# Optimization experiments

Hardware: AMD Instinct MI355X
Metric: run time of the kernel (lower is better)

The kernel has to match this reference:

```python
"""Two layers of a hybrid diffusion / flow-matching backbone over latent tokens.

Each layer is a single adaLN-modulated mixer sub-layer built from parallel head groups
(Hymba-style). The pre-RMSNormed input goes through ONE combined input projection whose
columns are partitioned into
  * head group A: chunked spatial-gating MLP (gMLP SGU over 128-token chunks, bidirectional,
    one 128x128 position-mixing matrix per channel group) + its SiLU gate path,
  * head group B: grouped-query softmax attention with per-head QK RMSNorm and 2-D axial
    rotary positions over the latent grid (row = t // GRID_W, col = t % GRID_W),
    swept in 128-query blocks, + its SiLU gate path.
Both gated branch outputs are concatenated and mapped by ONE output projection, then added
to the residual stream through the adaLN gate.

Context tokens are an un-noised prefix of the same trunk: same weights, modulated by c_ctx,
reading only context tokens; latent queries attend in one softmax to all latent keys plus
all context keys; the chunk MLP treats context and latent as separate sequences.

Inputs:  x (BATCH, SEQ, D_MODEL), c (BATCH, D_MODEL), ctx (BATCH, CTX_LEN, D_MODEL),
         c_ctx (D_MODEL,), plus per-layer parameters stacked over DEPTH.
Output:  latent stream (BATCH, SEQ, D_MODEL).
"""
import jax, jax.numpy as jnp
from jax import lax

D_MODEL = 2048
BATCH = 4
SEQ = 4096
DEPTH = 2

GRID_W = 64
CTX_LEN = 256
D_MIX = D_MODEL
SGU_WIDTH = D_MIX // 2
SGU_GROUPS = 8
SGU_GROUP_DIM = SGU_WIDTH // SGU_GROUPS
CHUNK = 128
ATTN_WIDTH = D_MIX - SGU_WIDTH
HEAD_DIM = 128
N_Q_HEADS = ATTN_WIDTH // HEAD_DIM
N_KV_HEADS = 2
KV_WIDTH = N_KV_HEADS * HEAD_DIM
Q_BLOCK = 128
ROPE_THETA = 10000.0
EPS = 1e-6
SPLIT_POINTS = (
    SGU_WIDTH,
    2 * SGU_WIDTH,
    3 * SGU_WIDTH,
    3 * SGU_WIDTH + ATTN_WIDTH,
    3 * SGU_WIDTH + ATTN_WIDTH + KV_WIDTH,
    3 * SGU_WIDTH + ATTN_WIDTH + 2 * KV_WIDTH,
)
KV_START = SPLIT_POINTS[3]
KV_END = SPLIT_POINTS[5]
D_IN = SPLIT_POINTS[5] + ATTN_WIDTH


def rms_norm(x, w):
    xf = x.astype(jnp.float32)
    y = xf * lax.rsqrt(jnp.mean(xf * xf, axis=-1, keepdims=True) + EPS)
    return (y * w.astype(jnp.float32)).astype(x.dtype)


def modulation(cond, w_mod, b_mod):
    m = jax.nn.silu(cond) @ w_mod + b_mod
    m = m.reshape(-1, 1, 3 * D_MODEL)
    return jnp.split(m, 3, axis=-1)


def axial_rope_tables(n_tokens, dtype):
    rows = n_tokens // GRID_W
    row_id = jnp.broadcast_to(jnp.arange(rows)[:, None], (rows, GRID_W)).reshape(-1)
    col_id = jnp.broadcast_to(jnp.arange(GRID_W)[None, :], (rows, GRID_W)).reshape(-1)
    axis_dim = HEAD_DIM // 2
    inv_freq = ROPE_THETA ** (-jnp.arange(0, axis_dim, 2, dtype=jnp.float32) / axis_dim)
    ang_r = row_id.astype(jnp.float32)[:, None] * inv_freq[None, :]
    ang_c = col_id.astype(jnp.float32)[:, None] * inv_freq[None, :]
    ang = jnp.concatenate([ang_r, ang_r, ang_c, ang_c], axis=-1)
    return jnp.cos(ang).astype(dtype), jnp.sin(ang).astype(dtype)


def _rotate_half(t):
    t1, t2 = jnp.split(t, 2, axis=-1)
    return jnp.concatenate([-t2, t1], axis=-1)


def apply_axial_rope(x, cos, sin):
    x_r, x_c = jnp.split(x, 2, axis=-1)
    rot = jnp.concatenate([_rotate_half(x_r), _rotate_half(x_c)], axis=-1)
    return x * cos + rot * sin


def split_heads(t, n_heads):
    b, n, _ = t.shape
    return t.reshape(b, n, n_heads, HEAD_DIM).transpose(0, 2, 1, 3)


def merge_heads(t):
    b, h, n, d = t.shape
    return t.transpose(0, 2, 1, 3).reshape(b, n, h * d)


def kv_heads(k, v, k_norm_w):
    return rms_norm(split_heads(k, N_KV_HEADS), k_norm_w), split_heads(v, N_KV_HEADS)


def blocked_gqa(q, k, v):
    b, hq, nq, d = q.shape
    rep = hq // N_KV_HEADS
    qb = q.reshape(b, N_KV_HEADS, rep, nq // Q_BLOCK, Q_BLOCK, d)
    qb = jnp.moveaxis(qb, 3, 0)
    scale = HEAD_DIM ** -0.5

    def one_block(q_blk):
        s = jnp.einsum('bgrqd,bgkd->bgrqk', q_blk, k, preferred_element_type=jnp.float32) * scale
        p = jax.nn.softmax(s, axis=-1).astype(v.dtype)
        return jnp.einsum('bgrqk,bgkd->bgrqd', p, v)

    o = lax.map(one_block, qb)
    return jnp.moveaxis(o, 0, 3).reshape(b, hq, nq, d)


def chunk_sgu(u, v, w_sgu, b_sgu, v_norm_w):
    b, n, _ = u.shape
    u = jax.nn.gelu(u)
    v = jax.nn.gelu(v).reshape(b, n // CHUNK, CHUNK, SGU_GROUPS, SGU_GROUP_DIM)
    v = rms_norm(v, v_norm_w)
    s = jnp.einsum('gpq,bcqgd->bcpgd', w_sgu, v) + b_sgu.T[:, :, None]
    return u * s.reshape(b, n, SGU_WIDTH)


def setup_inputs(seed: int = 0) -> dict:
    key = jax.random.key(seed)
    ks = jax.random.split(key, 16)
    f32 = jnp.float32
    nrm = lambda k, shape: jax.random.normal(k, shape, f32)
    return {
        "x": nrm(ks[0], (BATCH, SEQ, D_MODEL)),
        "c": nrm(ks[1], (BATCH, D_MODEL)),
        "ctx": nrm(ks[2], (BATCH, CTX_LEN, D_MODEL)),
        "c_ctx": nrm(ks[3], (D_MODEL,)),
        "norm_w": 1.0 + 0.02 * nrm(ks[4], (DEPTH, D_MODEL)),
        "w_mod": 0.5 * D_MODEL ** -0.5 * nrm(ks[5], (DEPTH, D_MODEL, 3 * D_MODEL)),
        "b_mod": 0.01 * nrm(ks[6], (DEPTH, 3 * D_MODEL)),
        "w_in": D_MODEL ** -0.5 * nrm(ks[7], (DEPTH, D_MODEL, D_IN)),
        "w_sgu": CHUNK ** -0.5 * nrm(ks[8], (DEPTH, SGU_GROUPS, CHUNK, CHUNK)),
        "b_sgu": 1.0 + 0.02 * nrm(ks[9], (DEPTH, SGU_GROUPS, CHUNK)),
        "v_norm_w": 1.0 + 0.02 * nrm(ks[10], (DEPTH, SGU_GROUPS, SGU_GROUP_DIM)),
        "q_norm_w": 1.0 + 0.02 * nrm(ks[11], (DEPTH, HEAD_DIM)),
        "k_norm_w": 1.0 + 0.02 * nrm(ks[12], (DEPTH, HEAD_DIM)),
        "w_out": D_MIX ** -0.5 * nrm(ks[13], (DEPTH, D_MIX, D_MODEL)),
    }


def reference(x, c, ctx, c_ctx, norm_w, w_mod, b_mod, w_in, w_sgu, b_sgu, v_norm_w,
              q_norm_w, k_norm_w, w_out):
    n_lat = x.shape[1]
    cos, sin = axial_rope_tables(n_lat, x.dtype)
    xc = ctx
    for layer in range(DEPTH):
        last = layer == DEPTH - 1
        shift, scale, gate = modulation(c, w_mod[layer], b_mod[layer])
        shift_c, scale_c, gate_c = modulation(c_ctx, w_mod[layer], b_mod[layer])
        h = rms_norm(x, norm_w[layer]) * (1.0 + scale) + shift
        hc = rms_norm(xc, norm_w[layer]) * (1.0 + scale_c) + shift_c

        if last:
            proj_kv_c = hc @ w_in[layer][:, KV_START:KV_END]
            k_c, v_c = jnp.split(proj_kv_c, 2, axis=-1)
            kc, vc = kv_heads(k_c, v_c, k_norm_w[layer])
        else:
            proj_c = hc @ w_in[layer]
            u_c, v_c_sgu, za_c, q_c, k_c, v_c, zb_c = jnp.split(proj_c, SPLIT_POINTS, axis=-1)
            kc, vc = kv_heads(k_c, v_c, k_norm_w[layer])
            qc = rms_norm(split_heads(q_c, N_Q_HEADS), q_norm_w[layer])
            attn_c = blocked_gqa(qc, kc, vc)
            sgu_c = chunk_sgu(u_c, v_c_sgu, w_sgu[layer], b_sgu[layer], v_norm_w[layer])
            y_c = jnp.concatenate([sgu_c * jax.nn.silu(za_c),
                                   merge_heads(attn_c) * jax.nn.silu(zb_c)], axis=-1) @ w_out[layer]

        proj = h @ w_in[layer]
        u, v_sgu, za, q, k, v, zb = jnp.split(proj, SPLIT_POINTS, axis=-1)
        q = apply_axial_rope(rms_norm(split_heads(q, N_Q_HEADS), q_norm_w[layer]), cos, sin)
        k, v = kv_heads(k, v, k_norm_w[layer])
        k = apply_axial_rope(k, cos, sin)
        k_all = jnp.concatenate([kc, k], axis=2)
        v_all = jnp.concatenate([vc, v], axis=2)
        attn = blocked_gqa(q, k_all, v_all)
        sgu = chunk_sgu(u, v_sgu, w_sgu[layer], b_sgu[layer], v_norm_w[layer])
        y = jnp.concatenate([sgu * jax.nn.silu(za),
                             merge_heads(attn) * jax.nn.silu(zb)], axis=-1) @ w_out[layer]
        x = x + gate * y
        if not last:
            xc = xc + gate_c * y_c
    return x
```

## Files before the change

kernel.hip:

```cpp
#include <hip/hip_runtime.h>
#include <hip/hip_cooperative_groups.h>
#include <hip/hip_bf16.h>
#include <cstdio>
#include <cstdint>
namespace cg = cooperative_groups;

#ifndef MK_MULTI
#define MK_MULTI 0
#endif

constexpr int DM = 2048, NB = 4, SEQ = 4096, CTX = 256, RPB = CTX + SEQ, MROWS = NB * RPB, DIN = 5632;
constexpr int C_U = 0, C_V = 1024, C_ZA = 2048, C_Q = 3072, C_K = 4096, C_VA = 4352, C_ZB = 4608;
constexpr int TPB = RPB / 256;
constexpr float EPS = 1e-6f;
constexpr int NPHASE = 9;
constexpr size_t MiB = 1u << 20;
constexpr size_t WS_MOD = 0;
constexpr size_t WS_ROPE = 1 * MiB;
constexpr size_t WS_WSGU = 2 * MiB;
constexpr size_t WS_BAR = 3 * MiB;
constexpr size_t WS_XC1 = 4 * MiB;
constexpr size_t WS_WIN = 16 * MiB;
constexpr size_t WS_WOUT = 64 * MiB;
constexpr size_t WS_H = 80 * MiB;
constexpr size_t WS_P = 160 * MiB;
constexpr size_t WS_KC = 352 * MiB;
constexpr size_t WS_VC = 368 * MiB;
constexpr size_t WS_END = 384 * MiB;
constexpr int LDS_BYTES = 147456;
constexpr int XCH_OFF = 131072;

struct Args { const float* in[14]; float* out; unsigned char* ws; int ph_lo, ph_hi, coop, sub; };
#define LAS __attribute__((address_space(3)))
namespace pg8 {
#define PG8_LAS __attribute__((address_space(3)))
typedef unsigned short bf16_t;
typedef short bf16x8 __attribute__((ext_vector_type(8)));
typedef float f32x4 __attribute__((ext_vector_type(4)));
typedef unsigned u32x4 __attribute__((ext_vector_type(4)));
constexpr int BM = 256, BK = 64, HALF = 128, HTB = HALF * BK * 2  , STAGE_BYTES = 8 * HTB, NXCD = 8, WGM = 8;

__host__ __device__ __forceinline__ int lds_byte(int r, int c) { const int st = (r >> 4) * 2 + (c >> 5), rr = r & 15, cc = c & 31, ob = rr * 64 + cc * 2; return st * 1024 + (ob ^ (((ob >> 9) & 1) << 5)); }
__host__ __device__ __forceinline__ void stage_rc(int b, int& R, int& C) { const int st = b / 1024, sb = b % 1024, swz = sb ^ (((sb >> 9) & 1) << 5); R = (st >> 1) * 16 + swz / 64; C = (st & 1) * 32 + (swz % 64) / 2; }
__host__ __device__ __forceinline__ int perm32(int rho) { const int n = rho >> 4, i = rho & 15; return 8 * (i >> 2) + 4 * n + (i & 3); }

struct Unit { int pm, pn; };
struct Gemm { const bf16_t* A; const bf16_t* Bt; int M, N, K; };

struct StaticOrder {
    int nM, nN, nwg, G, c;
    __host__ __device__ void init(int M, int N, int G_, int c_) { nM = M / BM; nN = N / BM; nwg = nM * nN; G = G_; c = c_; }
    __host__ __device__ bool next(int i, Unit& u) const {
        const long L = (long)i * G + c; if (L >= nwg) return false;
        int wgid = (int)L; { const int q = nwg / NXCD, r = nwg % NXCD, xcd = wgid % NXCD, off = wgid / NXCD; wgid = (xcd < r ? xcd * (q + 1) : r * (q + 1) + (xcd - r) * q) + off; }
        const int nig = WGM * nN, gid = wgid / nig, fm = gid * WGM, gsz = (nM - fm) < WGM ? (nM - fm) : WGM;
        u.pm = fm + ((wgid % nig) % gsz); u.pn = (wgid % nig) / gsz; return true;
    }
    __device__ __forceinline__ void a_ready(const Unit&) const {}
    __device__ __forceinline__ void done(const Unit&) const {}
};

__device__ __forceinline__ unsigned cvt_pk_bf16(float lo, float hi) { unsigned r; asm volatile("v_cvt_pk_bf16_f32 %0, %1, %2" : "=v"(r) : "v"(lo), "v"(hi)); return r; }
typedef float f32x2 __attribute__((ext_vector_type(2)));
__device__ __forceinline__ f32x4 gelu4(f32x4 x) {
    f32x4 o;
#pragma unroll
    for (int i = 0; i < 4; ++i) { const float v = x[i], t = v * (1.f + 0.044715f * v * v); const float e = __builtin_amdgcn_exp2f(-2.3022081981f * t); o[i] = v * __builtin_amdgcn_rcpf(1.f + e); }
    return o;
}
__device__ __forceinline__ f32x4 silu4(f32x4 x) {
    f32x4 o;
#pragma unroll
    for (int i = 0; i < 4; ++i) { const float v = x[i]; const float e = __builtin_amdgcn_exp2f(-1.4426950409f * v); o[i] = v * __builtin_amdgcn_rcpf(1.f + e); }
    return o;
}
__device__ __forceinline__ void store8(bf16_t* p, f32x4 v0, f32x4 v1) {
    u32x4 w; w.x = cvt_pk_bf16(v0[0], v0[1]); w.y = cvt_pk_bf16(v0[2], v0[3]); w.z = cvt_pk_bf16(v1[0], v1[1]); w.w = cvt_pk_bf16(v1[2], v1[3]); *(u32x4*)p = w;
}
struct EpiIn {
    static constexpr bool PERM = true, AFTER_DRAIN = false;
    bf16_t* P; const float* vnw; const float* qnw; const float* knw; const float* ropec; const float* ropes; PG8_LAS float* xch; bf16_t* Kc; bf16_t* Vc;
    __device__ __forceinline__ void operator()(f32x4 (&acc)[2][2][4][2], const Unit& u, int wr, int wc, int fr, int fq) const {
        const int pn = u.pn;
        const int colw = wc * 32 + 8 * fq;
        bf16_t* base = P + (size_t)(u.pm * 256 + wr * 64 + fr) * 5632 + pn * 256 + colw;
        if (pn == 17) {
            const int b = u.pm / 17, rb = (u.pm % 17) * 256 + wr * 64 + fr;
            bf16_t* vb_ = Vc + ((size_t)(b * 2) * 4352 + rb) * 128 + colw;
#pragma unroll
            for (int ai = 0; ai < 2; ++ai)
#pragma unroll
                for (int m = 0; m < 4; ++m)
#pragma unroll
                    for (int bj = 0; bj < 2; ++bj) store8(vb_ + ((size_t)bj * 4352 + ai * 128 + m * 16) * 128, acc[ai][bj][m][0], acc[ai][bj][m][1]);
            return;
        }
        if (pn < 4 || (pn >= 8 && pn < 12) || pn >= 17) {
            const int act = pn < 4 ? 0 : (pn == 17 ? 2 : 1);
#pragma unroll
            for (int ai = 0; ai < 2; ++ai)
#pragma unroll
                for (int m = 0; m < 4; ++m) { bf16_t* rp = base + (size_t)(ai * 128 + m * 16) * 5632;
#pragma unroll
                    for (int bj = 0; bj < 2; ++bj) { f32x4 v0 = acc[ai][bj][m][0], v1 = acc[ai][bj][m][1];
                        if (act == 0) { v0 = gelu4(v0); v1 = gelu4(v1); } else if (act == 1) { v0 = silu4(v0); v1 = silu4(v1); }
                        store8(rp + bj * 128, v0, v1); } }
            return;
        }
        if (pn < 8) gn_path<true>(acc, u, wr, wc, fr, fq, base, colw); else gn_path<false>(acc, u, wr, wc, fr, fq, base, colw);
    }
    template <bool ISV>
    __device__ __forceinline__ void gn_path(const f32x4 (&acc)[2][2][4][2], const Unit& u, int wr, int wc, int fr, int fq, bf16_t* base, int colw) const {
        const int pn = u.pn;
#pragma unroll
        for (int ai = 0; ai < 2; ++ai)
#pragma unroll
            for (int m = 0; m < 4; ++m)
#pragma unroll
                for (int bj = 0; bj < 2; ++bj) { f32x4 a = acc[ai][bj][m][0], b = acc[ai][bj][m][1];
                    if (ISV) { a = gelu4(a); b = gelu4(b); }
                    float s = (a[0] * a[0] + a[1] * a[1]) + (a[2] * a[2] + a[3] * a[3]) + (b[0] * b[0] + b[1] * b[1]) + (b[2] * b[2] + b[3] * b[3]);
                    s += __shfl_xor(s, 16); s += __shfl_xor(s, 32);
                    if (fq == 0) xch[(ai * 128 + wr * 64 + m * 16 + fr) * 8 + bj * 4 + wc] = s;
                    if (ISV) __builtin_amdgcn_sched_barrier(0); }
        asm volatile("s_waitcnt lgkmcnt(0)" ::: "memory"); __builtin_amdgcn_s_barrier(); asm volatile("" ::: "memory");
        f32x4 w[2][2];
        if (ISV) {
#pragma unroll
            for (int bj = 0; bj < 2; ++bj)
#pragma unroll
                for (int n = 0; n < 2; ++n) w[bj][n] = *(const f32x4*)(vnw + ((pn - 4) * 2 + bj) * 128 + colw + 4 * n);
        } else {
            const float* nwp = pn < 16 ? qnw : knw; const int dlo = 64 * (wc >> 1) + 16 * (wc & 1) + 4 * fq;
            w[0][0] = *(const f32x4*)(nwp + dlo); w[0][1] = *(const f32x4*)(nwp + dlo + 32); w[1][0] = w[0][0]; w[1][1] = w[0][1];
        }
        const int jt = u.pm % 17;
        const bool rope = !ISV && jt != 0;
#pragma unroll
        for (int ai = 0; ai < 2; ++ai)
#pragma unroll
            for (int m = 0; m < 4; ++m) { const int rl = ai * 128 + wr * 64 + m * 16 + fr; bf16_t* rp = base + (size_t)(ai * 128 + m * 16) * 5632; size_t bjs = 128;
                if (!ISV) { if (pn == 16) { rp = Kc + ((size_t)((u.pm / 17) * 2) * 4352 + jt * 256 + rl) * 128 + colw; bjs = (size_t)4352 * 128; } }
// ... 13 lines not shown
    }
};
struct EpiOut {
    static constexpr bool PERM = false, AFTER_DRAIN = false;
    const float* xsrc; const float* csrc; float* xdst; float* cdst; const float* gate;
    __device__ __forceinline__ void operator()(f32x4 (&acc)[2][2][4][2], const Unit& u, int wr, int wc, int fr, int fq) const {
        const int b = u.pm / 17, jt = u.pm % 17;
        const float* src; float* dst; int grow;
        if (jt == 0) { const size_t off = (size_t)(b * 256) * 2048; src = csrc + off; dst = cdst + off; grow = 4; }
        else { const size_t off = (size_t)(b * 4096 + (jt - 1) * 256) * 2048; src = xsrc + off; dst = xdst + off; grow = b; }
        const int col0 = u.pn * 256 + wc * 32 + 4 * fq;
        f32x4 gv[2][2];
#pragma unroll
        for (int bj = 0; bj < 2; ++bj)
#pragma unroll
            for (int n = 0; n < 2; ++n) gv[bj][n] = *(const f32x4*)(gate + grow * 6144 + col0 + bj * 128 + n * 16);
#pragma unroll
        for (int ai = 0; ai < 2; ++ai)
#pragma unroll
            for (int m = 0; m < 4; ++m) { const size_t ro = (size_t)(wr * 64 + fr + ai * 128 + m * 16) * 2048 + col0;
                f32x4 xs[2][2];
#pragma unroll
                for (int bj = 0; bj < 2; ++bj)
#pragma unroll
                    for (int n = 0; n < 2; ++n) xs[bj][n] = *(const f32x4*)(src + ro + bj * 128 + n * 16);
#pragma unroll
                for (int bj = 0; bj < 2; ++bj)
#pragma unroll
                    for (int n = 0; n < 2; ++n) *(f32x4*)(dst + ro + bj * 128 + n * 16) = xs[bj][n] + gv[bj][n] * acc[ai][bj][m][n];
                if (m & 1) asm volatile("" ::: "memory"); }
    }
};
struct SchedX {
    int nM, nN, nwg, G, c, lat, extra;
    __device__ void init(int nM_, int nN_, int G_, int c_, int lat_, int extra_) { nM = nM_; nN = nN_; nwg = nM_ * nN_; G = G_; c = c_; lat = lat_; extra = extra_; }
    __device__ bool next(int i, Unit& u) const {
        long L = (long)i * G + c;
        if (L < nwg) {
            int wgid = (int)L; { const int q = nwg / NXCD, r = nwg % NXCD, xcd = wgid % NXCD, off = wgid / NXCD; wgid = (xcd < r ? xcd * (q + 1) : r * (q + 1) + (xcd - r) * q) + off; }
            const int nig = WGM * nN, gid = wgid / nig, fm = gid * WGM, gsz = (nM - fm) < WGM ? (nM - fm) : WGM;
            const int pmq = fm + ((wgid % nig) % gsz); u.pn = (wgid % nig) / gsz;
            u.pm = lat ? (pmq / 16) * 17 + 1 + (pmq % 16) : pmq; return true;
        }
        L -= nwg; if (L < extra) { u.pm = (int)(L >> 1) * 17; u.pn = 16 + (int)(L & 1); return true; }
        return false;
    }
    __device__ __forceinline__ void a_ready(const Unit&) const {}
    __device__ __forceinline__ void done(const Unit&) const {}
};
template <class Epi, class Sched, bool ALIGN_EPI = false, bool SP2 = false>
__device__ __forceinline__ void gemm_phase(PG8_LAS unsigned char* lds, const Gemm g, const Sched& S, const Epi& E) {
    int tid_ = threadIdx.x; asm volatile("" : "+v"(tid_));
    const int tid = tid_, wid = __builtin_amdgcn_readfirstlane(tid >> 6), lane = tid & 63, wr = wid >> 2, wc = wid & 3, fr = lane & 15, fq = lane >> 4;
    const int K = g.K, nt = K / BK;
    unsigned voffA[2], voffB[2];
#pragma unroll
    for (int i = 0; i < 2; ++i) { int R, C; stage_rc(tid * 16 + i * 8192, R, C); const int Rb = Epi::PERM ? ((R & ~31) + perm32(R & 31)) : R;
        voffA[i] = (unsigned)(R * K + C) * 2u; voffB[i] = (unsigned)(Rb * K + C) * 2u; }
    const size_t kstep = (size_t)(BK * 2);
    const size_t hstep = (size_t)HALF * K * 2;
    const size_t tstep = 2 * hstep;
    const unsigned ldsw = (unsigned)wid * 1024u;
    const int aoff = lds_byte(wr * 64 + fr, fq * 8), boff = lds_byte(wc * 32 + fr, fq * 8);
#define PG8_SA(b, h) (((b) * 2 + (h)) * HTB)
#define PG8_SB(b, h) ((4 + (b) * 2 + (h)) * HTB)
#define PG8_STAGE(bufoff, gbase, voff) do { _Pragma("unroll") for (int _i = 0; _i < 2; ++_i) \
        __builtin_amdgcn_global_load_lds((const unsigned*)((const char*)(gbase) + (voff)[_i]), (PG8_LAS unsigned*)(lds + (bufoff) + ldsw + _i * 8192), 16, 0, 0); } while (0)
#define PG8_LDA(dst, b, h) do { _Pragma("unroll") for (int m = 0; m < 4; ++m) _Pragma("unroll") for (int k = 0; k < 2; ++k) dst[m][k] = *(const PG8_LAS bf16x8*)(lds + PG8_SA(b, h) + aoff + m * 2048 + k * 1024); } while (0)
#define PG8_LDB(dst, b, h) do { _Pragma("unroll") for (int n = 0; n < 2; ++n) _Pragma("unroll") for (int k = 0; k < 2; ++k) dst[n][k] = *(const PG8_LAS bf16x8*)(lds + PG8_SB(b, h) + boff + n * 2048 + k * 1024); } while (0)
#define PG8_MMA(ai, bj, At, Bt) do { __builtin_amdgcn_s_setprio(1); _Pragma("unroll") for (int m = 0; m < 4; ++m) _Pragma("unroll") for (int n = 0; n < 2; ++n) _Pragma("unroll") for (int k = 0; k < 2; ++k) \
        acc[ai][bj][m][n] = __builtin_amdgcn_mfma_f32_16x16x32_bf16(Bt[n][k], At[m][k], acc[ai][bj][m][n], 0, 0, 0); __builtin_amdgcn_s_setprio(0); } while (0)
#define PG8_WAIT_V(n) asm volatile("s_waitcnt vmcnt(" #n ")" ::: "memory")
#define PG8_WAIT_L(n) asm volatile("s_waitcnt lgkmcnt(" #n ")" ::: "memory")
#define PG8_BAR __builtin_amdgcn_s_barrier()
#define PG8_SCHED __builtin_amdgcn_sched_barrier(0)
    Unit cur, nxt; int ui = 0;
    if (!S.next(0, cur)) return;
    f32x4 acc[2][2][4][2];
#pragma unroll
    for (int a = 0; a < 2; ++a)
#pragma unroll
        for (int b = 0; b < 2; ++b)
#pragma unroll
            for (int m = 0; m < 4; ++m)
#pragma unroll
                for (int n = 0; n < 2; ++n) acc[a][b][m][n] = (f32x4){0.f, 0.f, 0.f, 0.f};
    bf16x8 At[4][2], B0[2][2], B1[2][2];
    const char* cA = (const char*)g.A + (size_t)cur.pm * tstep; const char* cB = (const char*)g.Bt + (size_t)cur.pn * tstep;
    S.a_ready(cur);
    if constexpr (SP2) {
        PG8_STAGE(PG8_SB(0, 0), cB, voffB); PG8_STAGE(PG8_SB(0, 1), cB + hstep, voffB); PG8_STAGE(PG8_SA(0, 0), cA, voffA); PG8_STAGE(PG8_SA(0, 1), cA + hstep, voffA);
        if (wr == 1) PG8_BAR;
        PG8_WAIT_V(2); PG8_BAR;
        PG8_STAGE(PG8_SB(1, 0), cB + kstep, voffB); PG8_STAGE(PG8_SA(1, 0), cA + kstep, voffA); PG8_STAGE(PG8_SB(1, 1), cB + hstep + kstep, voffB);
        PG8_WAIT_V(6); PG8_BAR;
    } else {
        PG8_STAGE(PG8_SB(0, 0), cB, voffB); PG8_STAGE(PG8_SA(0, 0), cA, voffA); PG8_STAGE(PG8_SB(0, 1), cB + hstep, voffB); PG8_STAGE(PG8_SA(0, 1), cA + hstep, voffA);
        if (wr == 1) PG8_BAR;
        PG8_WAIT_V(4); PG8_BAR;
        PG8_STAGE(PG8_SB(1, 0), cB + kstep, voffB); PG8_STAGE(PG8_SA(1, 0), cA + kstep, voffA); PG8_STAGE(PG8_SB(1, 1), cB + hstep + kstep, voffB);
        PG8_WAIT_V(6); PG8_BAR;
    }
    for (;;) {
        const bool has_next = S.next(ui + 1, nxt);
        const char* nA = has_next ? (const char*)g.A + (size_t)nxt.pm * tstep : cA; const char* nB = has_next ? (const char*)g.Bt + (size_t)nxt.pn * tstep : cB;
        for (int t = 0; t < nt; t += 2) {
            const bool last = (t == nt - 2);
            const char* a1 = cA + (size_t)(t + 1) * kstep;
            const char* a2 = last ? nA : cA + (size_t)(t + 2) * kstep; const char* b2 = last ? nB : cB + (size_t)(t + 2) * kstep;
            const char* a3 = a2 + kstep; const char* b3 = b2 + kstep;
            if (last && has_next) S.a_ready(nxt);
            if constexpr (SP2) {
            PG8_LDB(B0, 0, 0); PG8_LDB(B1, 0, 1); PG8_SCHED; PG8_LDA(At, 0, 0); PG8_STAGE(PG8_SA(1, 1), a1 + hstep, voffA);
            PG8_WAIT_V(8); PG8_WAIT_L(0); PG8_BAR; PG8_MMA(0, 0, At, B0); PG8_MMA(0, 1, At, B1); PG8_BAR; PG8_SCHED;
            PG8_LDA(At, 0, 1); PG8_STAGE(PG8_SB(0, 0), b2, voffB); PG8_STAGE(PG8_SB(0, 1), b2 + hstep, voffB); PG8_STAGE(PG8_SA(0, 0), a2, voffA);
            PG8_WAIT_V(8); PG8_WAIT_L(0); PG8_BAR; PG8_MMA(1, 0, At, B0); PG8_MMA(1, 1, At, B1); PG8_BAR; PG8_SCHED;
            PG8_LDB(B0, 1, 0); PG8_LDB(B1, 1, 1); PG8_SCHED; PG8_LDA(At, 1, 0); PG8_STAGE(PG8_SA(0, 1), a2 + hstep, voffA);
            PG8_WAIT_V(8); PG8_WAIT_L(0); PG8_BAR; PG8_MMA(0, 0, At, B0); PG8_MMA(0, 1, At, B1); PG8_BAR; PG8_SCHED;
            PG8_LDA(At, 1, 1); PG8_STAGE(PG8_SB(1, 0), b3, voffB); PG8_STAGE(PG8_SB(1, 1), b3 + hstep, voffB); PG8_STAGE(PG8_SA(1, 0), a3, voffA);
            PG8_WAIT_V(8); PG8_WAIT_L(0); PG8_BAR; PG8_MMA(1, 0, At, B0); PG8_MMA(1, 1, At, B1); PG8_BAR; PG8_SCHED;
            } else {
            PG8_LDB(B0, 0, 0); PG8_SCHED; PG8_LDA(At, 0, 0); PG8_STAGE(PG8_SA(1, 1), a1 + hstep, voffA);
            PG8_WAIT_L(8); PG8_BAR; PG8_WAIT_L(0); PG8_MMA(0, 0, At, B0); PG8_BAR; PG8_SCHED;
            PG8_LDB(B1, 0, 1); PG8_STAGE(PG8_SB(0, 0), b2, voffB);
            PG8_BAR; PG8_WAIT_L(0); PG8_MMA(0, 1, At, B1); PG8_BAR;
            PG8_LDA(At, 0, 1); PG8_STAGE(PG8_SA(0, 0), a2, voffA);
            PG8_BAR; PG8_WAIT_L(0); PG8_MMA(1, 0, At, B0); PG8_BAR; PG8_SCHED;
            PG8_STAGE(PG8_SB(0, 1), b2 + hstep, voffB);
            PG8_WAIT_V(6); PG8_BAR; PG8_MMA(1, 1, At, B1); PG8_BAR;
            PG8_LDB(B0, 1, 0); PG8_SCHED; PG8_LDA(At, 1, 0); PG8_STAGE(PG8_SA(0, 1), a2 + hstep, voffA);
            PG8_WAIT_L(8); PG8_BAR; PG8_WAIT_L(0); PG8_MMA(0, 0, At, B0); PG8_BAR; PG8_SCHED;
            PG8_LDB(B1, 1, 1); PG8_STAGE(PG8_SB(1, 0), b3, voffB);
            PG8_BAR; PG8_WAIT_L(0); PG8_MMA(0, 1, At, B1); PG8_BAR;
            PG8_LDA(At, 1, 1); PG8_STAGE(PG8_SA(1, 0), a3, voffA);
            PG8_BAR; PG8_WAIT_L(0); PG8_MMA(1, 0, At, B0); PG8_BAR; PG8_SCHED;
            PG8_STAGE(PG8_SB(1, 1), b3 + hstep, voffB);
            PG8_WAIT_V(6); PG8_BAR; PG8_MMA(1, 1, At, B1); PG8_BAR;
            }
        }
        if constexpr (ALIGN_EPI) { if (wr == 0) PG8_BAR; }
        if constexpr (!Epi::AFTER_DRAIN) { E(acc, cur, wr, wc, fr, fq); S.done(cur); }
        if (!has_next) break;
#pragma unroll
        for (int a = 0; a < 2; ++a)
#pragma unroll
            for (int b = 0; b < 2; ++b)
#pragma unroll
                for (int m = 0; m < 4; ++m)
#pragma unroll
                    for (int n = 0; n < 2; ++n) acc[a][b][m][n] = (f32x4){0.f, 0.f, 0.f, 0.f};
        cur = nxt; cA = nA; cB = nB; ++ui;
        if constexpr (ALIGN_EPI) { if (wr == 1) PG8_BAR; }
    }
    PG8_WAIT_V(0);
    if constexpr (!ALIGN_EPI) { if (wr == 0) PG8_BAR; }
    PG8_BAR;
    if constexpr (Epi::AFTER_DRAIN) { E.fused(acc, cur, wr, wc, fr, fq, lds, wid, lane); S.done(cur); }
#undef PG8_SA
#undef PG8_SB
#undef PG8_STAGE
#undef PG8_LDA
#undef PG8_LDB
#undef PG8_MMA
#undef PG8_WAIT_V
#undef PG8_WAIT_L
#undef PG8_BAR
#undef PG8_SCHED
}
}
namespace at {
using bf16 = __hip_bfloat16;
constexpr int   D = 128, NW = 8, QBLK = 32, KVBLK = 64;
constexpr float SCALE = 0.088388347648318440f;
#ifndef ATTN_THR
// ... 236 lines not shown
}
__device__ __forceinline__ int physrow_in(int c) {
    if (c < C_Q || c >= C_VA) return c;
    const int d = c & 127; const int p = (d & 0x40) | ((d & 0x10) << 1) | ((d & 0xC) << 1) | ((d & 0x20) >> 3) | (d & 3);
    return (c & ~127) | p;
}
__device__ __forceinline__ void p0_transpose_item(const float* W, int K, int N, bf16_t* WT, bool perm, LAS float* scr, int item, int lane) {
    const int nblk = N / 32, kb = item / nblk, nb = item % nblk, k0 = 64 * kb, n0 = 32 * nb;
#pragma unroll 8
    for (int i = 0; i < 32; ++i) { const int kk = 2 * i + (lane >> 5); scr[kk * 33 + (lane & 31)] = W[(size_t)(k0 + kk) * N + n0 + (lane & 31)]; }
    LDS_WAIT(); asm volatile("" ::: "memory");
    const int c = lane & 7;
#pragma unroll
    for (int j = 0; j < 4; ++j) { const int n = (lane >> 3) + 8 * j; const LAS float* s = scr + (8 * c) * 33 + n;
        v4u o; o.x = pk2(s[0 * 33], s[1 * 33]); o.y = pk2(s[2 * 33], s[3 * 33]); o.z = pk2(s[4 * 33], s[5 * 33]); o.w = pk2(s[6 * 33], s[7 * 33]);
        const int rown = perm ? physrow_in(n0 + n) : (n0 + n);
        *(v4u*)(WT + (size_t)rown * K + k0 + 8 * c) = o; }
    LDS_WAIT(); asm volatile("" ::: "memory");
}
__device__ __forceinline__ void p0_prologue(const Args& a, LAS unsigned char* lds, int tid, int lane, int wave, int vcu, int G) {
    float* mod = (float*)(a.ws + WS_MOD);
    {
        LAS float* sl = (LAS float*)lds; LAS float* red = (LAS float*)(lds + 40960);
        for (int i = tid; i < 5 * 2048; i += 512) { const float v = (i < 4 * 2048) ? a.in[1][i] : a.in[3][i - 4 * 2048]; sl[i] = v / (1.f + __expf(-v)); }
        __syncthreads();
        const int cgp = tid % 12, kl = tid / 12;
        for (int item = vcu; item < 256; item += G) {
            const int l = item >> 7, j0 = (item & 127) * 48;
            if (kl < 42) {
                f32x4 acc[5];
#pragma unroll
                for (int r = 0; r < 5; ++r) acc[r] = (f32x4){0.f, 0.f, 0.f, 0.f};
                const float* wp = a.in[5] + (size_t)l * 2048 * 6144 + j0 + cgp * 4;
#pragma unroll 12
                for (int k = kl; k < 2048; k += 42) { const f32x4 w = *(const f32x4*)(wp + (size_t)k * 6144);
#pragma unroll
                    for (int r = 0; r < 5; ++r) acc[r] += sl[r * 2048 + k] * w; }
#pragma unroll
                for (int r = 0; r < 5; ++r) *(LAS f32x4*)(red + (kl * 5 + r) * 48 + cgp * 4) = acc[r];
            }
            __syncthreads();
            if (tid < 240) { const int r = tid / 48, c = tid % 48; float s = 0.f;
                for (int q = 0; q < 42; ++q) s += red[(q * 5 + r) * 48 + c];
                mod[(l * 5 + r) * 6144 + j0 + c] = s + a.in[6][l * 6144 + j0 + c]; }
            __syncthreads();
        }
    }
    if (vcu == G - 1) {
        float* rc = (float*)(a.ws + WS_ROPE); float* rs = rc + 2048;
        for (int idx = tid; idx < 2048; idx += 512) { const int pos = idx >> 5, i = idx & 31;
            const float inv = exp2f(-(float)(2 * i) * (1.f / 64.f) * 13.287712379549449f);
            const float ang = (float)pos * inv; rc[idx] = cosf(ang); rs[idx] = sinf(ang); }
    }
    {
        v4u* Wf = (v4u*)(a.ws + WS_WSGU);
        for (int idx = vcu * 512 + tid; idx < 2 * 8 * 4 * 8 * 64; idx += G * 512) { const int ln = idx & 63, ts = (idx >> 6) & 7, pbb = (idx >> 9) & 3, lg = idx >> 11;
            const float* q = a.in[8] + ((size_t)lg * 128 + 32 * pbb + (ln & 31)) * 128 + 16 * ts + 8 * (ln >> 5);
            const f32x4 lo = *(const f32x4*)q, hh = *(const f32x4*)(q + 4);
            v4u o; o.x = pk2(lo[0], lo[1]); o.y = pk2(lo[2], lo[3]); o.z = pk2(hh[0], hh[1]); o.w = pk2(hh[2], hh[3]); Wf[idx] = o; }
    }
    {
        LAS float* scr = (LAS float*)(lds + wave * 16384);
        const int gw = vcu * 8 + wave, NGW = G * 8;
        bf16_t* WinT = (bf16_t*)(a.ws + WS_WIN); bf16_t* WoutT = (bf16_t*)(a.ws + WS_WOUT);
        constexpr int I_IN = 32 * (DIN / 32), I_OUT = 32 * (DM / 32), I_L = I_IN + I_OUT;
        for (int it = gw; it < 2 * I_L; it += NGW) { const int l = it / I_L; const int r = it - l * I_L;
            if (r < I_IN) p0_transpose_item(a.in[7] + (size_t)l * DM * DIN, DM, DIN, WinT + (size_t)l * DIN * DM, true, scr, r, lane);
            else p0_transpose_item(a.in[13] + (size_t)l * DM * DM, DM, DM, WoutT + (size_t)l * DM * DM, false, scr, r - I_IN, lane); }
    }
}
__device__ __forceinline__ void pA_norm(const Args& a, int l, int gw, int NGW, int lane_) {
    int lane = lane_; asm volatile("" : "+v"(lane));
    const float* mod = (const float*)(a.ws + WS_MOD) + (size_t)l * 5 * 6144;
    const float* nw = a.in[4] + l * DM;
    const float* xc1 = (const float*)(a.ws + WS_XC1);
    bf16_t* H = (bf16_t*)(a.ws + WS_H);
    const int rpw = (MROWS + NGW - 1) / NGW;
    const int R0 = gw * rpw, R1 = (R0 + rpw < MROWS) ? R0 + rpw : MROWS;
    int cur = -1; f32x4 g[8], sh[8];
    for (int R = R0; R < R1; ++R) {
        const int b = R / RPB, rb = R - b * RPB; const bool isctx = rb < CTX; const int rm = isctx ? 4 : b;
        const float* src = (l == 0) ? (isctx ? a.in[2] + (size_t)(b * CTX + rb) * DM : a.in[0] + (size_t)(b * SEQ + rb - CTX) * DM)
                                    : (isctx ? xc1 + (size_t)(b * CTX + rb) * DM : a.out + (size_t)(b * SEQ + rb - CTX) * DM);
        if (rm != cur) { cur = rm;
#pragma unroll
            for (int j = 0; j < 8; ++j) { const int c = 4 * lane + 256 * j; const f32x4 w = *(const f32x4*)(nw + c), sc = *(const f32x4*)(mod + rm * 6144 + 2048 + c);
                g[j] = w * (1.f + sc); sh[j] = *(const f32x4*)(mod + rm * 6144 + c); } }
        f32x4 v[8]; float s = 0.f;
#pragma unroll
        for (int j = 0; j < 8; ++j) { v[j] = *(const f32x4*)(src + 4 * lane + 256 * j); s += (v[j][0] * v[j][0] + v[j][1] * v[j][1]) + (v[j][2] * v[j][2] + v[j][3] * v[j][3]); }
        const float rstd = 1.f / sqrtf(wave_sum(s) * (1.f / DM) + EPS);
        unsigned long long* o8 = (unsigned long long*)(H + (size_t)R * DM) + lane;
#pragma unroll
        for (int j = 0; j < 8; ++j) { const f32x4 y = v[j] * rstd * g[j] + sh[j]; o8[64 * j] = (unsigned long long)pk2(y[0], y[1]) | ((unsigned long long)pk2(y[2], y[3]) << 32); }
    }
}

#define RLX_AGENT __ATOMIC_RELAXED, __HIP_MEMORY_SCOPE_AGENT
#define XB_TMO      128
#define XB_XCNT(j)  (256  + 64 * (j))
#define XB_XSUB(j)  (1280 + 64 * (j))
#define XB_XGEN(j)  (2304 + 64 * (j))
#define XB_TOP      3328
#define XB_TOPGEN   3392
#define XCD_BAR_WORDS 3456
#define XB_SPIN_CAP (1u << 18)

__device__ __forceinline__ unsigned xb_ld(unsigned* p)              { return __hip_atomic_load(p, __ATOMIC_RELAXED, __HIP_MEMORY_SCOPE_AGENT); }
__device__ __forceinline__ unsigned xb_add(unsigned* p, unsigned v) { return __hip_atomic_fetch_add(p, v, __ATOMIC_RELAXED, __HIP_MEMORY_SCOPE_AGENT); }
__device__ __forceinline__ unsigned xb_xcc_id() { return (unsigned)__builtin_amdgcn_s_getreg((3 << 11) | 20) & 0xFu; }
#define XB_SPIN(cond, bar) do { unsigned _sp = 0; while (cond) { __builtin_amdgcn_s_sleep(1); \
    if ((++_sp & 255u) == 0u) { if (xb_ld(&(bar)[XB_TMO])) break; if (_sp > XB_SPIN_CAP) { atomicAdd(&(bar)[XB_TMO], 1u); break; } } } } while (0)

struct XcdBarrier {
// ... 43 lines not shown
        } else {
            XB_SPIN(xb_ld(&bar[XB_XGEN(b.x)]) == gen, bar);
            __builtin_amdgcn_fence(__ATOMIC_ACQUIRE, "agent");
            asm volatile("s_waitcnt vmcnt(0)" ::: "memory");
        }
    }
    __syncthreads();
}

__global__ void __launch_bounds__(512, 2) mk_fwd(Args a) {
    extern __shared__ __attribute__((aligned(16))) unsigned char lds[];
    cg::grid_group grid = cg::this_grid();
    LAS unsigned char* L = (LAS unsigned char*)lds;
    const int tid = threadIdx.x, lane = tid & 63, wave = __builtin_amdgcn_readfirstlane(tid >> 6);
    const int G = gridDim.x, bx = blockIdx.x; const int vcu = (G % 8 == 0) ? (bx % 8) * (G / 8) + bx / 8 : bx;
    const int lo = a.ph_lo, hi = a.ph_hi;
#define IN(k) (lo <= (k) && (k) < hi)
#define SEAM(k) do { if (IN(k) && IN((k) + 1)) { if (a.coop == 2) grid.sync(); else xcd_barrier(xbar); } } while (0)
    volatile LAS unsigned* xst = (volatile LAS unsigned*)(L + XCH_OFF + 8192);
    if (tid < 2) xst[tid] = 0u;
    __syncthreads();
    XcdBarrier xbar; xbar.bar = (unsigned*)(a.ws + WS_BAR); xbar.x = 0; xbar.st = xst;
    if (a.coop) xbar = xcd_barrier_post((unsigned*)(a.ws + WS_BAR), xst);

    bf16_t* Hb = (bf16_t*)(a.ws + WS_H); bf16_t* Pb = (bf16_t*)(a.ws + WS_P);
    if (IN(0)) { p0_prologue(a, L, tid, lane, wave, vcu, G); }
    SEAM(0);
#pragma nounroll
    for (int l = 0; l < 2; ++l) {
        const int pb = 1 + 4 * l;
        if (IN(pb)) { pA_norm(a, l, vcu * 8 + wave, G * 8, lane); }
        SEAM(pb);
        if (IN(pb + 1)) {
            pg8::Gemm g{Hb, (const bf16_t*)(a.ws + WS_WIN) + (size_t)l * DIN * DM, MROWS, DIN, DM};
            pg8::SchedX S; if (l == 0) S.init(68, 22, G, bx, 0, 0); else S.init(64, 22, G, bx, 1, 8);
            pg8::EpiIn E{Pb, a.in[10] + l * 1024, a.in[11] + l * 128, a.in[12] + l * 128, (const float*)(a.ws + WS_ROPE), (const float*)(a.ws + WS_ROPE) + 2048, (LAS float*)(L + XCH_OFF), (bf16_t*)(a.ws + WS_KC), (bf16_t*)(a.ws + WS_VC)};
            pg8::gemm_phase<pg8::EpiIn, pg8::SchedX, true, true>(L, g, S, E);
        }
        SEAM(pb + 1);
        if (IN(pb + 2)) {
            const at::bf16* P = (const at::bf16*)Pb; at::bf16* YC = (at::bf16*)Hb;
#pragma nounroll
            for (int st = 0; st < 2; ++st) {
            const bool do_sgu = (((st ^ vcu) & 1) == 0);
            if (do_sgu) { if (a.sub & 1)
            at::sgu_phase(P, YC, (const at::bf16*)(a.ws + WS_WSGU) + (size_t)l * 8 * 128 * 128, a.in[9] + l * 8 * 128, vcu, G, l == 0 ? 136 * 8 : 128 * 8, (char*)lds, l); }
            else {
            const int ntot = (a.sub & 2) ? 512 + (l == 0 ? 32 : 0) : 0;
            for (int i = 0;; ++i) { int Li = i * G + vcu; if (Li >= 512) Li -= 64;
                if (Li >= ntot || (i >= 2 && Li < 512)) break;
                int b, h, qrow, seq;
                if (Li < 512) { const int qb = Li & 15; h = (Li >> 4) & 7; b = Li >> 7; qrow = b * RPB + CTX + qb * 256; seq = RPB; }
                else { const int c = Li - 512; b = c >> 3; h = c & 7; qrow = b * RPB; seq = CTX; }
                const long krow = (long)b * RPB; const int kvh = h >> 2;
                const long kvo = ((long)(b * 2 + kvh) * RPB) * 128;
                at::attn_dense_body(P + (long)qrow * DIN + C_Q + h * 128, (const at::bf16*)(a.ws + WS_KC) + kvo, (const at::bf16*)(a.ws + WS_VC) + kvo,
                                    P + (long)qrow * DIN + C_ZB + h * 128, YC + (long)qrow * DM + 1024 + h * 128, seq, (char*)lds);
                __syncthreads(); } }
            __syncthreads(); }
        }
        SEAM(pb + 2);
        if (IN(pb + 3)) {
            pg8::Gemm g{Hb, (const bf16_t*)(a.ws + WS_WOUT) + (size_t)l * DM * DM, MROWS, DM, DM};
            pg8::SchedX S; if (l == 0) S.init(68, 8, G, bx, 0, 0); else S.init(64, 8, G, bx, 1, 0);
            pg8::EpiOut E{l == 0 ? a.in[0] : a.out, a.in[2], a.out, (float*)(a.ws + WS_XC1), (const float*)(a.ws + WS_MOD) + (size_t)l * 5 * 6144 + 4096};
            pg8::gemm_phase<pg8::EpiOut, pg8::SchedX, false, true>(L, g, S, E);
        }
        SEAM(pb + 3);
    }
#undef IN
#undef SEAM
}

extern "C" void kernel_launch(void* const* d_in, const int* in_sizes, int n_in, void* d_out, int out_size, void* d_ws, size_t ws_size, hipStream_t stream) {
    static int grid = 0;
    if (grid == 0) {
        if (n_in != 14 || in_sizes[0] != NB * SEQ * DM || out_size != NB * SEQ * DM || ws_size < WS_END) {
            fprintf(stderr, "kernel_launch: shape mismatch (n_in %d, in0 %d, out %d, ws %zu; need ws >= %zu); nothing launched\n", n_in, n_in > 0 ? in_sizes[0] : -1, out_size, ws_size, (size_t)WS_END); grid = -1; return; }
        int dev = 0, cus = 0, per_cu = 0;
        if (hipGetDevice(&dev) != hipSuccess || hipDeviceGetAttribute(&cus, hipDeviceAttributeMultiprocessorCount, dev) != hipSuccess) { fprintf(stderr, "kernel_launch: device query failed\n"); grid = -1; return; }
        if (hipFuncSetAttribute((const void*)mk_fwd, hipFuncAttributeMaxDynamicSharedMemorySize, LDS_BYTES) != hipSuccess) { fprintf(stderr, "kernel_launch: hipFuncSetAttribute failed\n"); grid = -1; return; }
        if (hipOccupancyMaxActiveBlocksPerMultiprocessor(&per_cu, (const void*)mk_fwd, 512, LDS_BYTES) != hipSuccess || per_cu < 1) { fprintf(stderr, "kernel_launch: occupancy query says %d blocks per CU\n", per_cu); per_cu = 1; }
        (void)hipGetLastError();
        grid = cus * 1;
    }
    if (grid < 0) return;
    Args a{};
    for (int i = 0; i < 14; ++i) a.in[i] = (const float*)d_in[i];
    a.out = (float*)d_out; a.ws = (unsigned char*)d_ws; a.sub = 3;
#if MK_MULTI
    for (int ph = 0; ph < NPHASE; ++ph) { a.ph_lo = ph; a.ph_hi = ph + 1; a.coop = 0;
        hipLaunchKernelGGL(mk_fwd, dim3(grid), dim3(512), LDS_BYTES, stream, a);
        const hipError_t le = hipPeekAtLastError(); if (le != hipSuccess) { fprintf(stderr, "kernel_launch: launch %d failed: %s\n", ph, hipGetErrorName(le)); break; }
#ifdef PROBE_PH
        if ((PROBE_PH >> ph) & 1) { a.sub = PROBE_SUB; hipLaunchKernelGGL(mk_fwd, dim3(grid), dim3(512), LDS_BYTES, stream, a); a.sub = 3; }
#endif
    }
// ... 9 lines not shown
```

Before: 1.900 ms.

## Defer layer-0 context output projection into layer-1 input GEMM with counters

When the grid is 256 workgroups, the layer-0 output GEMM now covers only latent rows. The 32 context-row tiles of that GEMM run as extra units inside the layer-1 input GEMM phase. Their epilogue writes the context residual, then uses per-batch atomic counters to apply the adaLN RMSNorm for the context rows, and the context K/V tiles wait on those counters. The context rows are skipped in the layer-1 norm phase. This removes a serial dependency and some phase load imbalance, at the cost of spin-waits and extra epilogue work; the modulation GEMV unroll is also reduced from 12 to 4.

```diff
diff --git a/kernel.hip b/kernel.hip
--- a/kernel.hip
+++ b/kernel.hip
@@ -44,8 +44,8 @@
 __host__ __device__ __forceinline__ void stage_rc(int b, int& R, int& C) { const int st = b / 1024, sb = b % 1024, swz = sb ^ (((sb >> 9) & 1) << 5); R = (st >> 1) * 16 + swz / 64; C = (st & 1) * 32 + (swz % 64) / 2; }
 __host__ __device__ __forceinline__ int perm32(int rho) { const int n = rho >> 4, i = rho & 15; return 8 * (i >> 2) + 4 * n + (i & 3); }
 
-struct Unit { int pm, pn; };
-struct Gemm { const bf16_t* A; const bf16_t* Bt; int M, N, K; };
+struct Unit { int pm, pn, kind; };
+struct Gemm { const bf16_t* A; const bf16_t* Bt; int M, N, K; const bf16_t* A2; const bf16_t* B2; };
 
 struct StaticOrder {
     int nM, nN, nwg, G, c;
@@ -80,7 +80,9 @@
 struct EpiIn {
     static constexpr bool PERM = true, AFTER_DRAIN = false;
     bf16_t* P; const float* vnw; const float* qnw; const float* knw; const float* ropec; const float* ropes; PG8_LAS float* xch; bf16_t* Kc; bf16_t* Vc;
+    const float* cx_in; const float* cx_gate; float* xc1; const float* nrm_w; const float* nrm_mod; bf16_t* Hout; unsigned* cnt;
     __device__ __forceinline__ void operator()(f32x4 (&acc)[2][2][4][2], const Unit& u, int wr, int wc, int fr, int fq) const {
+        if (u.kind == 1) { ctx_out(acc, u, wr, wc, fr, fq); return; }
         const int pn = u.pn;
         const int colw = wc * 32 + 8 * fq;
         bf16_t* base = P + (size_t)(u.pm * 256 + wr * 64 + fr) * 5632 + pn * 256 + colw;
@@ -108,6 +110,55 @@
             return;
         }
         if (pn < 8) gn_path<true>(acc, u, wr, wc, fr, fq, base, colw); else gn_path<false>(acc, u, wr, wc, fr, fq, base, colw);
+    }
+    __device__ __forceinline__ void ctx_out(const f32x4 (&acc)[2][2][4][2], const Unit& u, int wr, int wc, int fr, int fq) const {
+        const int b = u.pm / 17;
+        const int col0 = u.pn * 256 + wc * 32 + 8 * fq;
+        f32x4 gv[2][2];
+#pragma unroll
+        for (int bj = 0; bj < 2; ++bj)
+#pragma unroll
+            for (int n = 0; n < 2; ++n) gv[bj][n] = *(const f32x4*)(cx_gate + col0 + bj * 128 + 4 * n);
+        const size_t rbase = (size_t)(b * 256 + wr * 64 + fr) * 2048 + col0;
+#pragma unroll
+        for (int ai = 0; ai < 2; ++ai)
+#pragma unroll
+            for (int m = 0; m < 4; ++m) { const size_t ro = rbase + (size_t)(ai * 128 + m * 16) * 2048;
+                f32x4 xs[2][2];
+#pragma unroll
+                for (int bj = 0; bj < 2; ++bj)
+#pragma unroll
+                    for (int n = 0; n < 2; ++n) xs[bj][n] = *(const f32x4*)(cx_in + ro + bj * 128 + 4 * n);
+#pragma unroll
+                for (int bj = 0; bj < 2; ++bj)
+#pragma unroll
+                    for (int n = 0; n < 2; ++n) *(f32x4*)(xc1 + ro + bj * 128 + 4 * n) = xs[bj][n] + gv[bj][n] * acc[ai][bj][m][n];
+                if (m & 1) asm volatile("" ::: "memory"); }
+        const bool t0 = (wr == 0 && wc == 0 && fr == 0 && fq == 0);
+        asm volatile("s_waitcnt vmcnt(0)" ::: "memory"); __builtin_amdgcn_s_barrier(); asm volatile("" ::: "memory");
+        if (t0) { __builtin_amdgcn_fence(__ATOMIC_RELEASE, "agent"); asm volatile("s_waitcnt vmcnt(0)" ::: "memory");
+            __hip_atomic_fetch_add(cnt + 64 * b, 1u, __ATOMIC_RELAXED, __HIP_MEMORY_SCOPE_AGENT);
+            unsigned sp = 0; while (__hip_atomic_load(cnt + 64 * b, __ATOMIC_RELAXED, __HIP_MEMORY_SCOPE_AGENT) < 8u && ++sp < (1u << 18)) __builtin_amdgcn_s_sleep(2);
+            __builtin_amdgcn_fence(__ATOMIC_ACQUIRE, "agent"); asm volatile("s_waitcnt vmcnt(0)" ::: "memory"); }
+        __builtin_amdgcn_s_barrier(); asm volatile("" ::: "memory");
+        { const int w8 = wr * 4 + wc, lane = fr + 16 * fq;
+          f32x4 g[8], sh[8];
+#pragma unroll
+          for (int j = 0; j < 8; ++j) { const int c = 4 * lane + 256 * j; const f32x4 w = *(const f32x4*)(nrm_w + c), sc = *(const f32x4*)(nrm_mod + 2048 + c); g[j] = w * (1.f + sc); sh[j] = *(const f32x4*)(nrm_mod + c); }
+          for (int rr = 0; rr < 4; ++rr) { const int rb = u.pn * 32 + w8 * 4 + rr;
+              const float* src = xc1 + (size_t)(b * 256 + rb) * 2048;
+              f32x4 v[8]; float ss = 0.f;
+#pragma unroll
+              for (int j = 0; j < 8; ++j) { v[j] = *(const f32x4*)(src + 4 * lane + 256 * j); ss += (v[j][0] * v[j][0] + v[j][1] * v[j][1]) + (v[j][2] * v[j][2] + v[j][3] * v[j][3]); }
+#pragma unroll
+              for (int o = 1; o < 64; o <<= 1) ss += __shfl_xor(ss, o);
+              const float rstd = 1.f / sqrtf(ss * (1.f / 2048.f) + 1e-6f);
+              unsigned long long* o8 = (unsigned long long*)(Hout + (size_t)(b * 4352 + rb) * 2048) + lane;
+#pragma unroll
+              for (int j = 0; j < 8; ++j) { const f32x4 y = v[j] * rstd * g[j] + sh[j]; o8[64 * j] = (unsigned long long)cvt_pk_bf16(y[0], y[1]) | ((unsigned long long)cvt_pk_bf16(y[2], y[3]) << 32); } } }
+        asm volatile("s_waitcnt vmcnt(0)" ::: "memory"); __builtin_amdgcn_s_barrier(); asm volatile("" ::: "memory");
+        if (t0) { __builtin_amdgcn_fence(__ATOMIC_RELEASE, "agent"); asm volatile("s_waitcnt vmcnt(0)" ::: "memory");
+            __hip_atomic_fetch_add(cnt + 256 + 64 * b, 1u, __ATOMIC_RELAXED, __HIP_MEMORY_SCOPE_AGENT); }
     }
     template <bool ISV>
     __device__ __forceinline__ void gn_path(const f32x4 (&acc)[2][2][4][2], const Unit& u, int wr, int wc, int fr, int fq, bf16_t* base, int colw) const {
@@ -187,16 +238,29 @@
     }
 };
 struct SchedX {
-    int nM, nN, nwg, G, c, lat, extra;
-    __device__ void init(int nM_, int nN_, int G_, int c_, int lat_, int extra_) { nM = nM_; nN = nN_; nwg = nM_ * nN_; G = G_; c = c_; lat = lat_; extra = extra_; }
+    int nM, nN, nwg, G, c, lat, extra, m2; unsigned* cnt;
+    __device__ void init(int nM_, int nN_, int G_, int c_, int lat_, int extra_, int m2_ = 0, unsigned* cnt_ = nullptr) { nM = nM_; nN = nN_; nwg = nM_ * nN_; G = G_; c = c_; lat = lat_; extra = extra_; m2 = m2_; cnt = cnt_; }
+    __device__ __forceinline__ void map(int wgid0, Unit& u) const {
+        int wgid = wgid0; { const int q = nwg / NXCD, r = nwg % NXCD, xcd = wgid % NXCD, off = wgid / NXCD; wgid = (xcd < r ? xcd * (q + 1) : r * (q + 1) + (xcd - r) * q) + off; }
+        const int nig = WGM * nN, gid = wgid / nig, fm = gid * WGM, gsz = (nM - fm) < WGM ? (nM - fm) : WGM;
+        const int pmq = fm + ((wgid % nig) % gsz); u.pn = (wgid % nig) / gsz;
+        u.pm = lat ? (pmq / 16) * 17 + 1 + (pmq % 16) : pmq;
+    }
     __device__ bool next(int i, Unit& u) const {
+        u.kind = 0;
+        if (m2) {
+            int ir = i;
+            if (c >= 128 && c < 160) { if (i == 0) { const int j = c - 128; u.kind = 1; u.pm = (j >> 3) * 17; u.pn = j & 7; return true; } ir = i - 1; }
+            const long L2 = (long)ir * G + c;
+            if (L2 < nwg) { map((int)L2, u); return true; }
+            if (c >= 160 && c < 168 && ir == 5) { const int j = c - 160, b = j >> 1; unsigned sp = 0;
+                while (__hip_atomic_load(cnt + 256 + 64 * b, __ATOMIC_RELAXED, __HIP_MEMORY_SCOPE_AGENT) < 8u && ++sp < (1u << 18)) __builtin_amdgcn_s_sleep(2);
+                __builtin_amdgcn_fence(__ATOMIC_ACQUIRE, "agent");
+                u.pm = b * 17; u.pn = 16 + (j & 1); return true; }
+            return false;
+        }
         long L = (long)i * G + c;
-        if (L < nwg) {
-            int wgid = (int)L; { const int q = nwg / NXCD, r = nwg % NXCD, xcd = wgid % NXCD, off = wgid / NXCD; wgid = (xcd < r ? xcd * (q + 1) : r * (q + 1) + (xcd - r) * q) + off; }
-            const int nig = WGM * nN, gid = wgid / nig, fm = gid * WGM, gsz = (nM - fm) < WGM ? (nM - fm) : WGM;
-            const int pmq = fm + ((wgid % nig) % gsz); u.pn = (wgid % nig) / gsz;
-            u.pm = lat ? (pmq / 16) * 17 + 1 + (pmq % 16) : pmq; return true;
-        }
+        if (L < nwg) { map((int)L, u); return true; }
         L -= nwg; if (L < extra) { u.pm = (int)(L >> 1) * 17; u.pn = 16 + (int)(L & 1); return true; }
         return false;
     }
@@ -241,7 +305,7 @@
 #pragma unroll
                 for (int n = 0; n < 2; ++n) acc[a][b][m][n] = (f32x4){0.f, 0.f, 0.f, 0.f};
     bf16x8 At[4][2], B0[2][2], B1[2][2];
-    const char* cA = (const char*)g.A + (size_t)cur.pm * tstep; const char* cB = (const char*)g.Bt + (size_t)cur.pn * tstep;
+    const char* cA = (const char*)(cur.kind ? g.A2 : g.A) + (size_t)cur.pm * tstep; const char* cB = (const char*)(cur.kind ? g.B2 : g.Bt) + (size_t)cur.pn * tstep;
     S.a_ready(cur);
     if constexpr (SP2) {
         PG8_STAGE(PG8_SB(0, 0), cB, voffB); PG8_STAGE(PG8_SB(0, 1), cB + hstep, voffB); PG8_STAGE(PG8_SA(0, 0), cA, voffA); PG8_STAGE(PG8_SA(0, 1), cA + hstep, voffA);
@@ -258,7 +322,7 @@
     }
     for (;;) {
         const bool has_next = S.next(ui + 1, nxt);
-        const char* nA = has_next ? (const char*)g.A + (size_t)nxt.pm * tstep : cA; const char* nB = has_next ? (const char*)g.Bt + (size_t)nxt.pn * tstep : cB;
+        const char* nA = has_next ? (const char*)(nxt.kind ? g.A2 : g.A) + (size_t)nxt.pm * tstep : cA; const char* nB = has_next ? (const char*)(nxt.kind ? g.B2 : g.Bt) + (size_t)nxt.pn * tstep : cB;
         for (int t = 0; t < nt; t += 2) {
             const bool last = (t == nt - 2);
             const char* a1 = cA + (size_t)(t + 1) * kstep;
@@ -294,7 +358,8 @@
             }
         }
         if constexpr (ALIGN_EPI) { if (wr == 0) PG8_BAR; }
-        if constexpr (!Epi::AFTER_DRAIN) { E(acc, cur, wr, wc, fr, fq); S.done(cur); }
+        if constexpr (!Epi::AFTER_DRAIN) { int fr_e = fr, fq_e = fq; asm volatile("" : "+v"(fr_e), "+v"(fq_e));
+            E(acc, cur, wr, wc, fr_e, fq_e); S.done(cur); }
         if (!has_next) break;
 #pragma unroll
         for (int a = 0; a < 2; ++a)
@@ -597,7 +662,7 @@
 #pragma unroll
                 for (int r = 0; r < 5; ++r) acc[r] = (f32x4){0.f, 0.f, 0.f, 0.f};
                 const float* wp = a.in[5] + (size_t)l * 2048 * 6144 + j0 + cgp * 4;
-#pragma unroll 12
+#pragma unroll 4
                 for (int k = kl; k < 2048; k += 42) { const f32x4 w = *(const f32x4*)(wp + (size_t)k * 6144);
 #pragma unroll
                     for (int r = 0; r < 5; ++r) acc[r] += sl[r * 2048 + k] * w; }
@@ -645,6 +710,7 @@
     int cur = -1; f32x4 g[8], sh[8];
     for (int R = R0; R < R1; ++R) {
         const int b = R / RPB, rb = R - b * RPB; const bool isctx = rb < CTX; const int rm = isctx ? 4 : b;
+        if (l == 1 && isctx && NGW == 2048) continue;
         const float* src = (l == 0) ? (isctx ? a.in[2] + (size_t)(b * CTX + rb) * DM : a.in[0] + (size_t)(b * SEQ + rb - CTX) * DM)
                                     : (isctx ? xc1 + (size_t)(b * CTX + rb) * DM : a.out + (size_t)(b * SEQ + rb - CTX) * DM);
         if (rm != cur) { cur = rm;
@@ -754,9 +820,11 @@
         if (IN(pb)) { pA_norm(a, l, vcu * 8 + wave, G * 8, lane); }
         SEAM(pb);
         if (IN(pb + 1)) {
-            pg8::Gemm g{Hb, (const bf16_t*)(a.ws + WS_WIN) + (size_t)l * DIN * DM, MROWS, DIN, DM};
-            pg8::SchedX S; if (l == 0) S.init(68, 22, G, bx, 0, 0); else S.init(64, 22, G, bx, 1, 8);
-            pg8::EpiIn E{Pb, a.in[10] + l * 1024, a.in[11] + l * 128, a.in[12] + l * 128, (const float*)(a.ws + WS_ROPE), (const float*)(a.ws + WS_ROPE) + 2048, (LAS float*)(L + XCH_OFF), (bf16_t*)(a.ws + WS_KC), (bf16_t*)(a.ws + WS_VC)};
+            const int m2 = (G == 256) ? 1 : 0;
+            pg8::Gemm g{Hb, (const bf16_t*)(a.ws + WS_WIN) + (size_t)l * DIN * DM, MROWS, DIN, DM, Hb, (const bf16_t*)(a.ws + WS_WOUT)};
+            pg8::SchedX S; if (l == 0) S.init(68, 22, G, bx, 0, 0); else S.init(64, 22, G, bx, 1, m2 ? 0 : 8, m2, (unsigned*)(a.ws + WS_BAR) + 3584);
+            pg8::EpiIn E{Pb, a.in[10] + l * 1024, a.in[11] + l * 128, a.in[12] + l * 128, (const float*)(a.ws + WS_ROPE), (const float*)(a.ws + WS_ROPE) + 2048, (LAS float*)(L + XCH_OFF), (bf16_t*)(a.ws + WS_KC), (bf16_t*)(a.ws + WS_VC),
+                         a.in[2], (const float*)(a.ws + WS_MOD) + 4 * 6144 + 4096, (float*)(a.ws + WS_XC1), a.in[4] + DM, (const float*)(a.ws + WS_MOD) + (5 + 4) * 6144, Hb, (unsigned*)(a.ws + WS_BAR) + 3584};
             pg8::gemm_phase<pg8::EpiIn, pg8::SchedX, true, true>(L, g, S, E);
         }
         SEAM(pb + 1);
@@ -784,7 +852,7 @@
         SEAM(pb + 2);
         if (IN(pb + 3)) {
             pg8::Gemm g{Hb, (const bf16_t*)(a.ws + WS_WOUT) + (size_t)l * DM * DM, MROWS, DM, DM};
-            pg8::SchedX S; if (l == 0) S.init(68, 8, G, bx, 0, 0); else S.init(64, 8, G, bx, 1, 0);
+            pg8::SchedX S; if (l == 0 && G != 256) S.init(68, 8, G, bx, 0, 0); else S.init(64, 8, G, bx, 1, 0);
             pg8::EpiOut E{l == 0 ? a.in[0] : a.out, a.in[2], a.out, (float*)(a.ws + WS_XC1), (const float*)(a.ws + WS_MOD) + (size_t)l * 5 * 6144 + 4096};
             pg8::gemm_phase<pg8::EpiOut, pg8::SchedX, false, true>(L, g, S, E);
         }
```

After: 1.877 ms. About the same (-1.2%).
